# Performance work log

Measured on AMD Instinct MI355X. Metric: run time of the kernel, lower is better.

Reference implementation:

```python
import jax, jax.numpy as jnp
from jax import lax
import numpy as np

D_MODEL = 2048
BATCH = 4
SEQ = 8192
DEPTH = 4

GRID_W = 64
CTX_LEN = 256
HEAD_DIM = 128
ROPE_THETA = 10000.0

RET_HEADS = 4
RET_DIM = RET_HEADS * HEAD_DIM
RET_CHUNK = 128
SWA_HEADS = 6
SWA_KV_HEADS = 2
SWA_GROUP = SWA_HEADS // SWA_KV_HEADS
SWA_WINDOW = 128
SWA_BLOCK = 128
MLA_HEADS = 6
MLA_Q_RANK = 512
MLA_KV_RANK = 256
MLA_NOPE_DIM = 128
MLA_ROPE_DIM = 64
MLA_V_DIM = 128
MLA_Q_BLOCK = 128
MLA_SCALE = (MLA_NOPE_DIM + MLA_ROPE_DIM) ** -0.5

MIX_WIDTH = RET_DIM + SWA_HEADS * HEAD_DIM + MLA_HEADS * MLA_V_DIM
IN_SPLITS = (RET_DIM, RET_DIM, RET_DIM, RET_DIM,
             SWA_HEADS * HEAD_DIM, SWA_KV_HEADS * HEAD_DIM, SWA_KV_HEADS * HEAD_DIM,
             MLA_Q_RANK, MLA_KV_RANK, MLA_ROPE_DIM)
IN_WIDTH = 4 * RET_DIM + (SWA_HEADS + 2 * SWA_KV_HEADS) * HEAD_DIM + MLA_Q_RANK + MLA_KV_RANK + MLA_ROPE_DIM

D_FF = 5632
CONV_W = 3
N_MOD = 6
LN_EPS = 1e-5
RMS_EPS = 1e-6
NEG_INF = -1e30
DEEPNORM_ALPHA = (2 * DEPTH) ** 0.25
DEEPNORM_BETA = (8 * DEPTH) ** -0.25


def layer_norm(x, g, b):
    xf = x.astype(jnp.float32)
    mu = jnp.mean(xf, -1, keepdims=True)
    var = jnp.mean(jnp.square(xf - mu), -1, keepdims=True)
    return ((xf - mu) * lax.rsqrt(var + LN_EPS)).astype(x.dtype) * g + b


def rms_norm(x, g=None):
    xf = x.astype(jnp.float32)
    y = (xf * lax.rsqrt(jnp.mean(jnp.square(xf), -1, keepdims=True) + RMS_EPS)).astype(x.dtype)
    return y if g is None else y * g


def heads(t, n):
    return t.reshape(t.shape[:-1] + (n, t.shape[-1] // n))


def axial_rope_tables(n_tokens, dim):
    rows = n_tokens // GRID_W
    r, cc = jnp.meshgrid(jnp.arange(rows, dtype=jnp.float32), jnp.arange(GRID_W, dtype=jnp.float32), indexing="ij")
    r = r.reshape(-1)
    cc = cc.reshape(-1)
    n_freq = dim // 4
    inv = ROPE_THETA ** (-jnp.arange(n_freq, dtype=jnp.float32) / n_freq)
    ang_r = r[:, None] * inv
    ang_c = cc[:, None] * inv
    ang = jnp.concatenate([ang_r, ang_r, ang_c, ang_c], axis=-1)
    return jnp.cos(ang), jnp.sin(ang)


def apply_rope(x, cos, sin):
    nq = x.shape[-1] // 4
    xr = x.reshape(x.shape[:-1] + (2, 2, nq))
    rot = jnp.stack([-xr[..., 1, :], xr[..., 0, :]], axis=-2).reshape(x.shape)
    return x * cos[:, None, :].astype(x.dtype) + rot * sin[:, None, :].astype(x.dtype)


def retention_scan(q, k, v, log_gamma, state0):
    B, L, H, dk = q.shape
    dv = v.shape[-1]
    C = RET_CHUNK
    N = L // C
    dt = q.dtype
    qc = q.reshape(B, N, C, H, dk)
    kc = k.reshape(B, N, C, H, dk)
    vc = v.reshape(B, N, C, H, dv)
    pos = jnp.arange(C, dtype=jnp.float32)
    diff = pos[:, None] - pos[None, :]
    intra = jnp.where(diff >= 0, jnp.exp(log_gamma[:, None, None] * jnp.maximum(diff, 0.0)), 0.0).astype(dt)
    q_decay = jnp.exp(log_gamma[:, None] * (pos + 1.0)).astype(dt)
    k_decay = jnp.exp(log_gamma[:, None] * (C - 1.0 - pos)).astype(dt)
    chunk_decay = jnp.exp(log_gamma * C).astype(dt)[None, :, None, None]
    scores = jnp.einsum("bnihd,bnjhd->bnhij", qc, kc) * intra
    inner = jnp.einsum("bnhij,bnjhe->bnihe", scores, vc)
    kv = jnp.einsum("bnjhd,bnjhe,hj->nbhde", kc, vc, k_decay)

    def step(s, kv_n):
        return chunk_decay * s + kv_n, s

    s_final, s_in = lax.scan(step, state0, kv)
    cross = jnp.einsum("bnihd,nbhde,hi->bnihe", qc, s_in, q_decay)
    return (inner + cross).reshape(B, L, H, dv), s_final


def retention_bidir(q, k, v, lg_f, lg_b, s0_f, s0_b):
    out_f, s_f = retention_scan(q, k, v, lg_f, s0_f)
    out_b, s_b = retention_scan(q[:, ::-1], k[:, ::-1], v[:, ::-1], lg_b, s0_b)
    return out_f + out_b[:, ::-1], s_f, s_b


def softmax_with_sink(s, sink_kg):
    col = jnp.broadcast_to(sink_kg[:, :, None, None], s.shape[:-1] + (1,))
    p = jax.nn.softmax(jnp.concatenate([s, col], axis=-1), axis=-1)
    return p[..., :-1]


def swa_latent(q, k, v, k_ctx, v_ctx, sink_kg):
    B, L, H, d = q.shape
    Cb = SWA_BLOCK
    N = L // Cb
    qb = q.reshape(B, N, Cb, SWA_KV_HEADS, SWA_GROUP, d)

    def band(t):
        tp = jnp.pad(t, ((0, 0), (Cb, Cb), (0, 0), (0, 0))).reshape(B, N + 2, Cb, SWA_KV_HEADS, d)
        return jnp.concatenate([tp[:, :-2], tp[:, 1:-1], tp[:, 2:]], axis=2)

    kw, vw = band(k), band(v)
    scale = d ** -0.5
    s_loc = jnp.einsum("bnqkgd,bnskd->bnkgqs", qb, kw).astype(jnp.float32) * scale
    n_i = jnp.arange(N)[:, None, None]
    q_i = jnp.arange(Cb)[None, :, None]
    s_j = jnp.arange(3 * Cb)[None, None, :]
    key_pos = n_i * Cb + s_j - Cb
    valid = (jnp.abs(key_pos - (n_i * Cb + q_i)) <= SWA_WINDOW) & (key_pos >= 0) & (key_pos < L)
    s_loc = jnp.where(valid[None, :, None, None], s_loc, NEG_INF)
    s_ctx = jnp.einsum("bnqkgd,btkd->bnkgqt", qb, k_ctx).astype(jnp.float32) * scale
    p = softmax_with_sink(jnp.concatenate([s_loc, s_ctx], axis=-1), sink_kg).astype(v.dtype)
    out = (jnp.einsum("bnkgqs,bnskd->bnqkgd", p[..., :3 * Cb], vw)
           + jnp.einsum("bnkgqt,btkd->bnqkgd", p[..., 3 * Cb:], v_ctx))
    return out.reshape(B, L, H * d)


def swa_context(q, k, v, sink_kg):
    B, T, H, d = q.shape
    qg = q.reshape(B, T, SWA_KV_HEADS, SWA_GROUP, d)
    s = jnp.einsum("btkgd,bskd->bkgts", qg, k).astype(jnp.float32) * d ** -0.5
    p = softmax_with_sink(s, sink_kg).astype(v.dtype)
    return jnp.einsum("bkgts,bskd->btkgd", p, v).reshape(B, T, H * d)


def mla_project(cq, ckv, kr, q_norm, w_uq, kv_norm, w_ukv, cos, sin):
    B, L, _ = cq.shape
    q = (rms_norm(cq, q_norm) @ w_uq).reshape(B, L, MLA_HEADS, MLA_NOPE_DIM + MLA_ROPE_DIM)
    q_nope, q_rope = q[..., :MLA_NOPE_DIM], q[..., MLA_NOPE_DIM:]
    kv = (rms_norm(ckv, kv_norm) @ w_ukv).reshape(B, L, MLA_HEADS, MLA_NOPE_DIM + MLA_V_DIM)
    k_nope, v = kv[..., :MLA_NOPE_DIM], kv[..., MLA_NOPE_DIM:]
    k_rope = kr[:, :, None, :]
    if cos is not None:
        q_rope = apply_rope(q_rope, cos, sin)
        k_rope = apply_rope(k_rope, cos, sin)
    return q_nope, q_rope, k_nope, k_rope[:, :, 0], v


def mla_attend(q_nope, q_rope, k_nope, k_rope, v):
    s = (jnp.einsum("bqhd,bshd->bhqs", q_nope, k_nope)
         + jnp.einsum("bqhr,bsr->bhqs", q_rope, k_rope)).astype(jnp.float32) * MLA_SCALE
    p = jax.nn.softmax(s, axis=-1).astype(v.dtype)
    return jnp.einsum("bhqs,bshd->bqhd", p, v)


def mla_latent(qn, qr, kn, kr, v):
    B, L, H, _ = qn.shape
    N = L // MLA_Q_BLOCK

    def blocks(t):
        return jnp.moveaxis(t.reshape((B, N, MLA_Q_BLOCK) + t.shape[2:]), 1, 0)

    out = lax.map(lambda qs: mla_attend(qs[0], qs[1], kn, kr, v), (blocks(qn), blocks(qr)))
    return jnp.moveaxis(out, 0, 1).reshape(B, L, H * MLA_V_DIM)


def conv_ffn(h, w_up, conv_w, conv_b, w_down):
    L = h.shape[1]
    u, g = jnp.split(h @ w_up, 2, axis=-1)
    pad = CONV_W // 2
    gp = jnp.pad(g, ((0, 0), (pad, pad), (0, 0)))
    g = sum(gp[:, j:j + L] * conv_w[j] for j in range(CONV_W)) + conv_b
    return (jax.nn.silu(g) * u) @ w_down


def setup_inputs(seed: int = 0) -> dict:
    key = jax.random.key(seed)
    ks = jax.random.split(key, 24)
    f32 = jnp.float32

    def nrm(k, shape, scale):
        return jax.random.normal(k, shape, f32) * scale

    gam = 1.0 - 2.0 ** (-5.0 - np.arange(RET_HEADS))
    logit = jnp.asarray(np.log(gam / (1.0 - gam)), f32)
    return {
        "x": nrm(ks[0], (BATCH, SEQ, D_MODEL), 1.0),
        "c": nrm(ks[1], (BATCH, D_MODEL), 1.0),
        "ctx": nrm(ks[2], (BATCH, CTX_LEN, D_MODEL), 1.0),
        "c_ctx": nrm(ks[3], (D_MODEL,), 1.0),
        "ada_w": nrm(ks[4], (DEPTH, D_MODEL, N_MOD * D_MODEL), 0.5 * D_MODEL ** -0.5),
        "ada_b": nrm(ks[5], (DEPTH, N_MOD * D_MODEL), 0.02),
        "w_in": nrm(ks[6], (DEPTH, D_MODEL, IN_WIDTH), D_MODEL ** -0.5),
        "ret_decay_fwd": logit + nrm(ks[7], (DEPTH, RET_HEADS), 0.1),
        "ret_decay_bwd": logit + nrm(ks[8], (DEPTH, RET_HEADS), 0.1),
        "swa_sink": nrm(ks[9], (DEPTH, SWA_HEADS), 0.5),
        "mla_q_norm": 1.0 + nrm(ks[10], (DEPTH, MLA_Q_RANK), 0.02),
        "mla_w_uq": nrm(ks[11], (DEPTH, MLA_Q_RANK, MLA_HEADS * (MLA_NOPE_DIM + MLA_ROPE_DIM)), MLA_Q_RANK ** -0.5),
        "mla_kv_norm": 1.0 + nrm(ks[12], (DEPTH, MLA_KV_RANK), 0.02),
        "mla_w_ukv": nrm(ks[13], (DEPTH, MLA_KV_RANK, MLA_HEADS * (MLA_NOPE_DIM + MLA_V_DIM)), MLA_KV_RANK ** -0.5),
        "w_o": nrm(ks[14], (DEPTH, MIX_WIDTH, D_MODEL), DEEPNORM_BETA * MIX_WIDTH ** -0.5),
        "ln1_g": 1.0 + nrm(ks[15], (DEPTH, D_MODEL), 0.02),
        "ln1_b": nrm(ks[16], (DEPTH, D_MODEL), 0.02),
        "ffn_w_up": nrm(ks[17], (DEPTH, D_MODEL, 2 * D_FF), D_MODEL ** -0.5),
        "ffn_conv_w": nrm(ks[18], (DEPTH, CONV_W, D_FF), CONV_W ** -0.5),
        "ffn_conv_b": nrm(ks[19], (DEPTH, D_FF), 0.02),
        "ffn_w_down": nrm(ks[20], (DEPTH, D_FF, D_MODEL), DEEPNORM_BETA * D_FF ** -0.5),
        "ln2_g": 1.0 + nrm(ks[21], (DEPTH, D_MODEL), 0.02),
        "ln2_b": nrm(ks[22], (DEPTH, D_MODEL), 0.02),
    }


def reference(x, c, ctx, c_ctx, ada_w, ada_b, w_in, ret_decay_fwd, ret_decay_bwd, swa_sink,
              mla_q_norm, mla_w_uq, mla_kv_norm, mla_w_ukv, w_o, ln1_g, ln1_b,
              ffn_w_up, ffn_conv_w, ffn_conv_b, ffn_w_down, ln2_g, ln2_b):
    B, L, _ = x.shape
# ... rest of the reference not shown
```

## Files before the change

kernel.hip:

```cpp
#include <hip/hip_runtime.h>
#include <cstdio>
#include <cstdint>

#define LAS __attribute__((address_space(3)))
typedef unsigned short bf16_t;
typedef short bf16x8 __attribute__((ext_vector_type(8)));
typedef short s16x4 __attribute__((ext_vector_type(4)));
typedef float f32x4 __attribute__((ext_vector_type(4)));
typedef float f32x16 __attribute__((ext_vector_type(16)));
typedef unsigned u32x4 __attribute__((ext_vector_type(4)));
typedef unsigned u32x2 __attribute__((ext_vector_type(2)));

#ifndef MK_ONE_LAUNCH
#define MK_ONE_LAUNCH 1
#endif

constexpr int D = 2048, NB = 4, SEQ = 8192, DEPTH = 4, CTXL = 256;
constexpr int NLAT = NB * SEQ, NCTX = NB * CTXL, NROWS = NLAT + NCTX;
constexpr int INW = 4160, INWP = 4352, DFF = 5632, DFF2 = 11264;
constexpr int QUPW = 1152, QUPWP = 1280, KVUPW = 1536;
constexpr int NMOD = 6, MODW = NMOD * D;
constexpr float LN_EPS = 1e-5f, RMS_EPS = 1e-6f;
constexpr float ALPHA = 1.6817928305074292f;
constexpr float KSCALE = 0.08838834764831845f;
// ... 358 lines not shown
#pragma unroll
                        for (int n = 0; n < 2; ++n) s += (acc[ai][bj][m][n][0] + acc[ai][bj][m][n][1]) + (acc[ai][bj][m][n][2] + acc[ai][bj][m][n][3]);
            if (s == 123456.789f) MIX[0] = (bf16_t)1; return; }
        const int pmg = chunk < 0 ? u.pm : (u.pm < 64 ? 64 * chunk + u.pm : 128 + (u.pm - 64));
        const int row0 = pmg * BM + wr * 64 + fr;
#pragma unroll
        for (int ai = 0; ai < 2; ++ai)
#pragma unroll
            for (int m = 0; m < 4; ++m) { bf16_t* rp = MIX + (size_t)(row0 + ai * HALF + m * 16) * D + u.pn * BM + wc * 32 + 8 * fq;
#pragma unroll
                for (int bj = 0; bj < 2; ++bj) { const f32x4 v0 = acc[ai][bj][m][0], v1 = acc[ai][bj][m][1];
                    u32x4 w; w[0] = cvtpk(v0[0], v0[1]); w[1] = cvtpk(v0[2], v0[3]); w[2] = cvtpk(v1[0], v1[1]); w[3] = cvtpk(v1[2], v1[3]);
                    *(u32x4*)(rp + bj * HALF) = w; } }
    }
};
struct EpiUpConv {
    bf16_t* ACTc; float* SB; const float* cw; const float* cb; int chunk;
    static __device__ __forceinline__ float lane_prev(float x) { return __builtin_bit_cast(float, __builtin_amdgcn_update_dpp(0, __builtin_bit_cast(int, x), 0x121, 0xf, 0xf, false)); }
    static __device__ __forceinline__ float lane_next(float x) { return __builtin_bit_cast(float, __builtin_amdgcn_update_dpp(0, __builtin_bit_cast(int, x), 0x12f, 0xf, 0xf, false)); }
    __device__ __forceinline__ void operator()(const f32x4 (&acc)[2][2][4][2], const Unit& u, int wr, int wc, int fr, int fq) const {
        asm volatile("" : "+v"(fr), "+v"(fq));
        const int lpm = u.pm < 128 ? u.pm - 64 * chunk : 64 + (u.pm - 128);
        const int f0 = u.pn * 128 + wc * 32 + 8 * fq;
        f32x4 w0[2], w1[2], w2[2], bb[2];
#pragma unroll
        for (int n = 0; n < 2; ++n) { w0[n] = *(const f32x4*)(cw + f0 + 4 * n); w1[n] = *(const f32x4*)(cw + DFF + f0 + 4 * n); w2[n] = *(const f32x4*)(cw + 2 * DFF + f0 + 4 * n); bb[n] = *(const f32x4*)(cb + f0 + 4 * n); }
#pragma unroll
        for (int ai = 0; ai < 2; ++ai) {
            const int rg = lpm * BM + ai * HALF + wr * 64;
            const int smask = rg < FCH_LAT ? (SEQ - 1) : (CTXL - 1);
            const bool seq_first = (rg & smask) == 0, seq_last = ((rg + 63) & smask) == smask;
#pragma unroll
            for (int m = 0; m < 4; ++m) {
                u32x4 ow;
#pragma unroll
                for (int n = 0; n < 2; ++n) {
                    f32x4 gp, gn;
#pragma unroll
                    for (int e = 0; e < 4; ++e) {
                        const float pa_ = lane_prev(acc[ai][1][m][n][e]), pb_ = m > 0 ? lane_prev(acc[ai][1][m > 0 ? m - 1 : 0][n][e]) : 0.f;
                        const float na_ = lane_next(acc[ai][1][m][n][e]), nb_ = m < 3 ? lane_next(acc[ai][1][m < 3 ? m + 1 : 3][n][e]) : 0.f;
                        gp[e] = fr > 0 ? pa_ : pb_; gn[e] = fr < 15 ? na_ : nb_;
                    }
                    const f32x4 gc = acc[ai][1][m][n], uu = acc[ai][0][m][n];
                    const f32x4 z = w0[n] * gp + w1[n] * gc + w2[n] * gn + bb[n];
                    ow[2 * n] = cvtpk(silu_f(z[0]) * uu[0], silu_f(z[1]) * uu[1]); ow[2 * n + 1] = cvtpk(silu_f(z[2]) * uu[2], silu_f(z[3]) * uu[3]);
                    if (m == 0 && fr == 0) { float* sp = SB + ((size_t)(0 * NGRP + (rg >> 6)) * 3) * DFF + f0 + 4 * n; *(f32x4*)(sp + 2 * DFF) = gc; if (!seq_first) { *(f32x4*)sp = z; *(f32x4*)(sp + DFF) = uu; } }
                    if (m == 3 && fr == 15) { float* sp = SB + ((size_t)(1 * NGRP + (rg >> 6)) * 3) * DFF + f0 + 4 * n; *(f32x4*)(sp + 2 * DFF) = gc; if (!seq_last) { *(f32x4*)sp = z; *(f32x4*)(sp + DFF) = uu; } }
                }
                *(u32x4*)(ACTc + (size_t)(rg + 16 * m + fr) * DFF + f0) = ow;
            }
            asm volatile("" ::: "memory");
        }
    }
};
}

#define SBAR() __builtin_amdgcn_sched_barrier(0)
__device__ __forceinline__ int crow(int r, int hi) { return (r & 3) + 8 * (r >> 2) + 4 * hi; }
template <int DQK> __device__ __forceinline__ int kswz(int row, int cb) {
    if (DQK == 128) return row * 256 + (cb ^ ((row & 15) << 4));
    return row * 384 + (cb ^ (((row >> 1) & 7) << 4));
}
__device__ __forceinline__ int v_st(int k, int c) { const int kk = (k & ~0xC) | ((k & 4) << 1) | ((k & 8) >> 1); return ((kk >> 3) * 4 + (c >> 5)) * 512 + ((kk & 7) * 32 + (c & 31)) * 2; }
__device__ __forceinline__ int v_rd_base(int lane) { return ((lane & 3) << 3) | (((lane >> 2) & 3) << 6) | (((lane >> 4) & 1) << 5) | (((lane >> 5) & 1) << 8); }
constexpr int v_rd_off(int d0, int ks, int half) { return d0 * 512 + ks * 4096 + half * 2048; }
template <int OFF> __device__ __forceinline__ s16x4 tr_read(int vb) {
    s16x4 r; asm volatile("ds_read_b64_tr_b16 %0, %1 offset:%2" : "=&v"(r) : "v"(vb), "i"(OFF) : "memory"); return r;
}
#define PKLH(L, H) (bf16x8){L[0], L[1], L[2], L[3], H[0], H[1], H[2], H[3]}
template <int D0> __device__ __forceinline__ void pv_one(f32x16& od, int vb, bf16x8 pa0, bf16x8 pa1, bf16x8 pa2, bf16x8 pa3) {
    const s16x4 l0 = tr_read<v_rd_off(D0, 0, 0)>(vb), h0 = tr_read<v_rd_off(D0, 0, 1)>(vb), l1 = tr_read<v_rd_off(D0, 1, 0)>(vb), h1 = tr_read<v_rd_off(D0, 1, 1)>(vb);
    const s16x4 l2 = tr_read<v_rd_off(D0, 2, 0)>(vb), h2 = tr_read<v_rd_off(D0, 2, 1)>(vb), l3 = tr_read<v_rd_off(D0, 3, 0)>(vb), h3 = tr_read<v_rd_off(D0, 3, 1)>(vb);
    asm volatile("s_waitcnt lgkmcnt(0)" ::: "memory"); SBAR();
    od = __builtin_amdgcn_mfma_f32_32x32x16_bf16(pa0, PKLH(l0, h0), od, 0, 0, 0);
    od = __builtin_amdgcn_mfma_f32_32x32x16_bf16(pa1, PKLH(l1, h1), od, 0, 0, 0);
    od = __builtin_amdgcn_mfma_f32_32x32x16_bf16(pa2, PKLH(l2, h2), od, 0, 0, 0);
    od = __builtin_amdgcn_mfma_f32_32x32x16_bf16(pa3, PKLH(l3, h3), od, 0, 0, 0);
}
__device__ __forceinline__ void pv_d0(f32x16* o, int vb, bf16x8 pa0, bf16x8 pa1, bf16x8 pa2, bf16x8 pa3) {
    pv_one<0>(o[0], vb, pa0, pa1, pa2, pa3); pv_one<1>(o[1], vb, pa0, pa1, pa2, pa3); pv_one<2>(o[2], vb, pa0, pa1, pa2, pa3); pv_one<3>(o[3], vb, pa0, pa1, pa2, pa3);
}
template <int DQK> __device__ __forceinline__ void qkt(f32x16& p0, f32x16& p1, const char* Ks, const bf16x8* qr, int r32, int hi) {
    p0 = f32x16{}; p1 = f32x16{};
#pragma unroll
    for (int d0 = 0; d0 < DQK / 16; ++d0) { const int cb = (d0 * 16 + hi * 8) * 2;
        const bf16x8 b0 = *reinterpret_cast<const bf16x8*>(Ks + kswz<DQK>(r32, cb));
        const bf16x8 b1 = *reinterpret_cast<const bf16x8*>(Ks + kswz<DQK>(32 + r32, cb));
        p0 = __builtin_amdgcn_mfma_f32_32x32x16_bf16(b0, qr[d0], p0, 0, 0, 0);
        p1 = __builtin_amdgcn_mfma_f32_32x32x16_bf16(b1, qr[d0], p1, 0, 0, 0); }
}
#define PK4(P, BASE, OUT) do { const unsigned a0_ = cvtpk(P[BASE + 0], P[BASE + 1]), a1_ = cvtpk(P[BASE + 2], P[BASE + 3]);   \
    const unsigned b0_ = cvtpk(P[BASE + 4], P[BASE + 5]), b1_ = cvtpk(P[BASE + 6], P[BASE + 7]);                              \
    auto r0_ = __builtin_amdgcn_permlane32_swap(a0_, b0_, false, false); auto r1_ = __builtin_amdgcn_permlane32_swap(a1_, b1_, false, false); \
    u32x4 w_ = {r0_[0], r1_[0], r0_[1], r1_[1]}; OUT = *reinterpret_cast<bf16x8*>(&w_); } while (0)

template <int SC1000> struct SmC { };
constexpr float THR = 8.f;
__device__ __forceinline__ void partialSM(f32x16& p0, f32x16& p1, float& m_reg, float& mn, float& alpha, const float C, const float thr_raw) {
    float pmax = p0[0];
#pragma unroll
    for (int r = 1; r < 16; ++r) pmax = fmaxf(pmax, p0[r]);
#pragma unroll
    for (int r = 0; r < 16; ++r) pmax = fmaxf(pmax, p1[r]);
    { auto rr = __builtin_amdgcn_permlane32_swap(__float_as_uint(pmax), __float_as_uint(pmax), false, false);
      pmax = fmaxf(__uint_as_float(rr[0]), __uint_as_float(rr[1])); }
    if (__builtin_expect(__all(pmax - m_reg <= thr_raw), 1)) { mn = m_reg; alpha = 1.f; }
    else { mn = fmaxf(m_reg, pmax); alpha = __builtin_amdgcn_exp2f((m_reg - mn) * C); m_reg = mn; }
    const float mnC = -mn * C;
#pragma unroll
    for (int r = 0; r < 16; ++r) p0[r] = fmaf(p0[r], C, mnC);
#pragma unroll
    for (int r = 0; r < 16; ++r) p1[r] = fmaf(p1[r], C, mnC);
#pragma unroll
    for (int r = 0; r < 16; ++r) p0[r] = __builtin_amdgcn_exp2f(p0[r]);
}
__device__ __forceinline__ void finishSM(f32x16& p0, f32x16& p1, float alpha, float& l_reg, bf16x8& pa0, bf16x8& pa1, bf16x8& pa2, bf16x8& pa3) {
#pragma unroll
    for (int r = 0; r < 16; ++r) p1[r] = __builtin_amdgcn_exp2f(p1[r]);
    float ps = 0;
#pragma unroll
    for (int r = 0; r < 16; ++r) ps += p0[r];
#pragma unroll
    for (int r = 0; r < 16; ++r) ps += p1[r];
    { auto rr = __builtin_amdgcn_permlane32_swap(__float_as_uint(ps), __float_as_uint(ps), false, false);
      ps = __uint_as_float(rr[0]) + __uint_as_float(rr[1]); }
    l_reg = l_reg * alpha + ps;
    PK4(p0, 0, pa0); PK4(p0, 8, pa1); PK4(p1, 0, pa2); PK4(p1, 8, pa3);
}

constexpr int KVBLK = 64;
struct AttnArgs {
    const bf16_t* Q; int ldq;
    const bf16_t* K; int ldk;
    const bf16_t* KR; int ldkr;
    const bf16_t* V; int ldv;
    bf16_t* O; int ldo;
    int nt;
    int seg0_tiles, seg0_row, seg1_row;
    int qpos0;
    int masked;
    float sink_l2; int has_sink;
    float C;
};
template <int DQK>
__device__ __forceinline__ void attn_body(const AttnArgs& a, char* lds) {
    constexpr int SHM_V = KVBLK * 128 * 2, SHM_K = KVBLK * DQK * 2;
    const int tid = otid(), wid = tid >> 6, lane = tid & 63, r32 = lane & 31, hi = lane >> 5;
    char* V_lds = lds; char* K_lds = lds + 2 * SHM_V;
    float* ws = (float*)(lds + 2 * SHM_V + 2 * SHM_K) + wid * 64; float* li_l = ws; float* al_l = ws + 32;
    float m_reg = -1e30f, l_reg = 0; f32x16 o[4] = {}; bf16x8 qr[DQK / 16];
    const float C = a.C, thr_raw = THR * LOG2E / a.C;
    const bf16_t* Qw = a.Q + (long)(wid * 32 + r32) * a.ldq + hi * 8;
#pragma unroll
    for (int d0 = 0; d0 < DQK / 16; ++d0) qr[d0] = *reinterpret_cast<const bf16x8*>(Qw + d0 * 16);
    const int sr = tid >> 4, sc = (tid & 15) * 8, vst0 = v_st(sr, sc), vst1 = v_st(32 + sr, sc);
    const int kst0 = kswz<DQK>(sr, sc * 2), kst1 = kswz<DQK>(32 + sr, sc * 2);
    const int sr2 = tid >> 3, sc2 = (tid & 7) * 8, kst2 = (DQK == 192) ? kswz<DQK>(sr2, 256 + sc2 * 2) : 0;
    const int vb0 = (int)(uintptr_t)V_lds + v_rd_base(lane);
    bf16x8 vs0, vs1, ks0, ks1, ks2;
    __syncthreads();
#define TILE_ROW(j) ((j) < a.seg0_tiles ? a.seg0_row + 64 * (j) : ((a.masked && (unsigned)(a.qpos0 - 128 + 64 * ((j) - a.seg0_tiles)) >= (unsigned)SEQ) ? a.seg0_row : a.seg1_row + 64 * ((j) - a.seg0_tiles)))
#define SLOAD(j) do { const long kr_ = TILE_ROW(j); \
    vs0 = *reinterpret_cast<const bf16x8*>(a.V + (kr_ + sr) * a.ldv + sc); vs1 = *reinterpret_cast<const bf16x8*>(a.V + (kr_ + 32 + sr) * a.ldv + sc); \
    ks0 = *reinterpret_cast<const bf16x8*>(a.K + (kr_ + sr) * a.ldk + sc); ks1 = *reinterpret_cast<const bf16x8*>(a.K + (kr_ + 32 + sr) * a.ldk + sc); \
    if (DQK == 192) ks2 = *reinterpret_cast<const bf16x8*>(a.KR + (kr_ + sr2) * a.ldkr + sc2); } while (0)
#define SWRITE(b) do { *(bf16x8*)(V_lds + (b) * SHM_V + vst0) = vs0; *(bf16x8*)(V_lds + (b) * SHM_V + vst1) = vs1; \
    *(bf16x8*)(K_lds + (b) * SHM_K + kst0) = ks0; *(bf16x8*)(K_lds + (b) * SHM_K + kst1) = ks1; \
    if (DQK == 192) *(bf16x8*)(K_lds + (b) * SHM_K + kst2) = ks2; } while (0)
#define SWAIT() asm volatile("s_waitcnt vmcnt(0)" ::: "memory")
#define RESC(al) do { if (__any((al) < 1.f)) { if (hi == 0) al_l[r32] = (al); asm volatile("s_waitcnt lgkmcnt(0)" ::: "memory"); \
    _Pragma("unroll") for (int d = 0; d < 4; ++d) _Pragma("unroll") for (int r = 0; r < 16; ++r) o[d][r] *= al_l[crow(r, hi)]; } } while (0)
#define MASK(P0, P1, j) do { if (a.masked && (j) >= a.seg0_tiles) { const int kp0_ = a.qpos0 - 128 + 64 * ((j) - a.seg0_tiles), qp_ = a.qpos0 + wid * 32 + r32; \
// ... 24 lines not shown
    float rli[16];
#pragma unroll
    for (int r = 0; r < 16; ++r) rli[r] = __builtin_amdgcn_rcpf(li_l[crow(r, hi)]);
    __syncthreads();
    { unsigned short* stg = (unsigned short*)(lds + wid * 8704);
#pragma unroll
      for (int r = 0; r < 16; ++r) { const int orow = crow(r, hi);
#pragma unroll
          for (int d0 = 0; d0 < 4; ++d0) stg[orow * 136 + d0 * 32 + r32] = (unsigned short)(cvtpk(o[d0][r] * rli[r], 0.f) & 0xffffu); }
      asm volatile("s_waitcnt lgkmcnt(0)" ::: "memory");
      bf16_t* Ow = a.O + (long)(wid * 32) * a.ldo;
#pragma unroll
      for (int i = 0; i < 8; ++i) { const int q = lane + 64 * i, row = q >> 4, c8 = (q & 15) * 8;
          *(u32x4*)(Ow + (long)row * a.ldo + c8) = *(const u32x4*)(stg + row * 136 + c8); } }
#undef TILE_ROW
#undef SLOAD
#undef SWRITE
#undef SWAIT
#undef RESC
#undef MASK
}

__device__ __forceinline__ int ret_row0(int bb, int n) { return n == 32 ? NLAT + bb * CTXL : bb * SEQ + n * 256; }
__device__ __forceinline__ float log2_sigmoid(float x) { return -log1pf(__expf(-x)) * LOG2E; }

__device__ __forceinline__ void ret_kv_unit(const bf16_t* PROJ, float* KVS, int bb, int h, int n, float lgf2, float lgb2, char* lds) {
    const int tid = otid(), wid = tid >> 6, lane = tid & 63, r32 = lane & 31, hi = lane >> 5;
    const int dir = wid >> 2, ablk = wid & 3;
    const int sr = tid >> 4, sc = (tid & 15) * 8, vst0 = v_st(sr, sc), vst1 = v_st(32 + sr, sc);
    const long R0 = ret_row0(bb, n);
    const bf16_t* Kg = PROJ + R0 * INW + 512 + h * 128; const bf16_t* Vg = PROJ + R0 * INW + 1024 + h * 128;
    const int vbK = (int)(uintptr_t)lds + dir * 16384 + v_rd_base(lane) + ablk * 512;
    const int vbV = (int)(uintptr_t)lds + 32768 + v_rd_base(lane);
    f32x16 acc[4] = {};
    u32x4 kq[2]; bf16x8 vq[2];
#pragma unroll
    for (int i = 0; i < 2; ++i) { const int j = sr + 32 * i; kq[i] = *reinterpret_cast<const u32x4*>(Kg + (long)j * INW + sc); vq[i] = *reinterpret_cast<const bf16x8*>(Vg + (long)j * INW + sc); }
    for (int t = 0; t < 4; ++t) {
        __syncthreads();
#pragma unroll
        for (int i = 0; i < 2; ++i) {
            const int j = 64 * t + sr + 32 * i;
            const u32x4 kv = kq[i];
            const bf16x8 vv = vq[i];
            const float kf = __builtin_amdgcn_exp2f(lgf2 * (float)(255 - j)), kb = __builtin_amdgcn_exp2f(lgb2 * (float)j);
            u32x4 wf, wb;
#pragma unroll
            for (int e = 0; e < 4; ++e) { const float lo = bflo(kv[e]), hh = bfhi(kv[e]); wf[e] = cvtpk(lo * kf, hh * kf); wb[e] = cvtpk(lo * kb, hh * kb); }
            const int vo = i ? vst1 : vst0;
            *(u32x4*)(lds + vo) = wf; *(u32x4*)(lds + 16384 + vo) = wb; *(bf16x8*)(lds + 32768 + vo) = vv;
        }
        if (t < 3) {
#pragma unroll
            for (int i = 0; i < 2; ++i) { const int j = 64 * (t + 1) + sr + 32 * i; kq[i] = *reinterpret_cast<const u32x4*>(Kg + (long)j * INW + sc); vq[i] = *reinterpret_cast<const bf16x8*>(Vg + (long)j * INW + sc); }
        }
        __syncthreads();
#define RKV_STEP(KS) do { \
        const s16x4 al_ = tr_read<v_rd_off(0, KS, 0)>(vbK), ah_ = tr_read<v_rd_off(0, KS, 1)>(vbK); \
        const s16x4 l0_ = tr_read<v_rd_off(0, KS, 0)>(vbV), h0_ = tr_read<v_rd_off(0, KS, 1)>(vbV), l1_ = tr_read<v_rd_off(1, KS, 0)>(vbV), h1_ = tr_read<v_rd_off(1, KS, 1)>(vbV); \
        const s16x4 l2_ = tr_read<v_rd_off(2, KS, 0)>(vbV), h2_ = tr_read<v_rd_off(2, KS, 1)>(vbV), l3_ = tr_read<v_rd_off(3, KS, 0)>(vbV), h3_ = tr_read<v_rd_off(3, KS, 1)>(vbV); \
        asm volatile("s_waitcnt lgkmcnt(0)" ::: "memory"); SBAR(); \
        const bf16x8 af_ = PKLH(al_, ah_); \
        acc[0] = __builtin_amdgcn_mfma_f32_32x32x16_bf16(af_, PKLH(l0_, h0_), acc[0], 0, 0, 0); \
        acc[1] = __builtin_amdgcn_mfma_f32_32x32x16_bf16(af_, PKLH(l1_, h1_), acc[1], 0, 0, 0); \
        acc[2] = __builtin_amdgcn_mfma_f32_32x32x16_bf16(af_, PKLH(l2_, h2_), acc[2], 0, 0, 0); \
        acc[3] = __builtin_amdgcn_mfma_f32_32x32x16_bf16(af_, PKLH(l3_, h3_), acc[3], 0, 0, 0); } while (0)
        RKV_STEP(0); RKV_STEP(1); RKV_STEP(2); RKV_STEP(3);
#undef RKV_STEP
    }
    float* outp = KVS + ((((size_t)bb * 4 + h) * 2 + dir) * 33 + n) * 16384;
#pragma unroll
    for (int r = 0; r < 16; ++r) { const int dk = 32 * ablk + crow(r, hi);
#pragma unroll
        for (int d = 0; d < 4; ++d) outp[dk * 128 + 32 * d + r32] = acc[d][r]; }
}

__device__ __forceinline__ void ret_scan(const float* KVS, bf16_t* SIN, const float* dec_f, const float* dec_b, int gtid, int gthreads) {
    for (int it = gtid; it < NB * 4 * 2 * 4096; it += gthreads) {
        const int e4 = it & 4095, dir = (it >> 12) & 1, h = (it >> 13) & 3, bb = it >> 15;
        const float lg2 = log2_sigmoid(dir ? dec_b[h] : dec_f[h]); const float cd = __builtin_amdgcn_exp2f(lg2 * 256.0f);
        const size_t base = ((((size_t)bb * 4 + h) * 2 + dir) * 33) * 16384 + (size_t)e4 * 4;
        f32x4 s = *(const f32x4*)(KVS + base + (size_t)32 * 16384);
        *(u32x2*)(SIN + base + (size_t)32 * 16384) = (u32x2){0u, 0u};
        f32x4 kva[8], kvb[8];
#define SCAN_N(i) (dir ? 31 - (i) : (i))
#define SCAN_LOAD(KV, NB) do { _Pragma("unroll") for (int q = 0; q < 8; ++q) KV[q] = *(const f32x4*)(KVS + base + (size_t)SCAN_N((NB) * 8 + q) * 16384); } while (0)
#define SCAN_FOLD(KV, NB) do { _Pragma("unroll") for (int q = 0; q < 8; ++q) { st_bf16x4(SIN + base + (size_t)SCAN_N((NB) * 8 + q) * 16384, s); s = s * cd + KV[q]; } } while (0)
        SCAN_LOAD(kva, 0);
        SCAN_LOAD(kvb, 1); SBAR(); SCAN_FOLD(kva, 0);
        SCAN_LOAD(kva, 2); SBAR(); SCAN_FOLD(kvb, 1);
        SCAN_LOAD(kvb, 3); SBAR(); SCAN_FOLD(kva, 2);
        SCAN_FOLD(kvb, 3);
#undef SCAN_N
#undef SCAN_LOAD
#undef SCAN_FOLD
    }
}

__device__ __forceinline__ void ret_out_unit(const bf16_t* PROJ, const bf16_t* SIN, bf16_t* Y, int bb, int h, int n, float lgf2, float lgb2, char* lds) {
    const int tid = otid(), wid = tid >> 6, lane = tid & 63, r32 = lane & 31, hi = lane >> 5;
    const int sr = tid >> 4, sc = (tid & 15) * 8, vst0 = v_st(sr, sc), vst1 = v_st(32 + sr, sc);
    const int kst0 = kswz<128>(sr, sc * 2), kst1 = kswz<128>(32 + sr, sc * 2);
    const long R0 = ret_row0(bb, n);
    const bf16_t* Qg = PROJ + R0 * INW + h * 128; const bf16_t* Kg = Qg + 512; const bf16_t* Vg = Qg + 1024; const bf16_t* Gg = Qg + 1536;
    char* K_lds = lds; char* V_lds = lds + 16384;
    const int vb0 = (int)(uintptr_t)V_lds + v_rd_base(lane);
    bf16x8 qr[8];
    const bf16_t* Qw = Qg + (long)(wid * 32 + r32) * INW + hi * 8;
#pragma unroll
    for (int d0 = 0; d0 < 8; ++d0) qr[d0] = *reinterpret_cast<const bf16x8*>(Qw + d0 * 16);
    f32x16 o[4] = {};
    const int iq = wid * 32 + r32;
    const bf16_t* S0 = SIN + ((((size_t)bb * 4 + h) * 2) * 33 + n) * 16384;
    bf16x8 kq[2], vq[2];
#pragma unroll
    for (int i = 0; i < 2; ++i) { const int j = sr + 32 * i; kq[i] = *reinterpret_cast<const bf16x8*>(Kg + (long)j * INW + sc); vq[i] = *reinterpret_cast<const bf16x8*>(Vg + (long)j * INW + sc); }
    for (int t = 0; t < 4; ++t) {
        __syncthreads();
#pragma unroll
        for (int i = 0; i < 2; ++i) { *(bf16x8*)(K_lds + (i ? kst1 : kst0)) = kq[i]; *(bf16x8*)(V_lds + (i ? vst1 : vst0)) = vq[i]; }
        if (t < 3) {
#pragma unroll
            for (int i = 0; i < 2; ++i) { const int j = 64 * (t + 1) + sr + 32 * i; kq[i] = *reinterpret_cast<const bf16x8*>(Kg + (long)j * INW + sc); vq[i] = *reinterpret_cast<const bf16x8*>(Vg + (long)j * INW + sc); }
        } else if (n != 32) {
#pragma unroll
            for (int i = 0; i < 2; ++i) vq[i] = *reinterpret_cast<const bf16x8*>(S0 + (sr + 32 * i) * 128 + sc);
        }
        __syncthreads();
        f32x16 p0, p1; qkt<128>(p0, p1, K_lds, qr, r32, hi);
#pragma unroll
        for (int r = 0; r < 16; ++r) {
            const int d0 = iq - (64 * t + crow(r, hi)), d1 = d0 - 32;
            const float m0 = d0 > 0 ? __builtin_amdgcn_exp2f(lgf2 * (float)d0) : (d0 < 0 ? __builtin_amdgcn_exp2f(lgb2 * (float)(-d0)) : 2.0f);
            const float m1 = d1 > 0 ? __builtin_amdgcn_exp2f(lgf2 * (float)d1) : (d1 < 0 ? __builtin_amdgcn_exp2f(lgb2 * (float)(-d1)) : 2.0f);
            p0[r] *= m0; p1[r] *= m1;
        }
        bf16x8 pa0, pa1, pa2, pa3; PK4(p0, 0, pa0); PK4(p0, 8, pa1); PK4(p1, 0, pa2); PK4(p1, 8, pa3);
        pv_d0(o, vb0, pa0, pa1, pa2, pa3);
    }
    if (n != 32) {
#pragma unroll
        for (int s4 = 0; s4 < 4; ++s4) {
            const int dir = s4 >> 1, ts = s4 & 1;
            const float qd = dir ? __builtin_amdgcn_exp2f(lgb2 * (float)(256 - iq)) : __builtin_amdgcn_exp2f(lgf2 * (float)(iq + 1));
            __syncthreads();
#pragma unroll
            for (int i = 0; i < 2; ++i) *(bf16x8*)(V_lds + (i ? vst1 : vst0)) = vq[i];
            if (s4 < 3) { const int d2 = (s4 + 1) >> 1, t2 = (s4 + 1) & 1; const bf16_t* Sn = S0 + (size_t)d2 * 33 * 16384;
#pragma unroll
                for (int i = 0; i < 2; ++i) vq[i] = *reinterpret_cast<const bf16x8*>(Sn + (64 * t2 + sr + 32 * i) * 128 + sc); }
            bf16x8 qs[4];
#pragma unroll
            for (int k = 0; k < 4; ++k) { const u32x4 w = *reinterpret_cast<const u32x4*>(&qr[4 * ts + k]); u32x4 x;
#pragma unroll
                for (int e = 0; e < 4; ++e) x[e] = cvtpk(bflo(w[e]) * qd, bfhi(w[e]) * qd);
                qs[k] = *reinterpret_cast<bf16x8*>(&x); }
            __syncthreads();
            pv_d0(o, vb0, qs[0], qs[1], qs[2], qs[3]);
        }
    }
    __syncthreads();
    { unsigned short* stg = (unsigned short*)(lds + wid * 8704);
#pragma unroll
      for (int r = 0; r < 16; ++r) {
          float ss = (o[0][r] * o[0][r] + o[1][r] * o[1][r]) + (o[2][r] * o[2][r] + o[3][r] * o[3][r]);
          ss += __shfl_xor(ss, 1); ss += __shfl_xor(ss, 2); ss += __shfl_xor(ss, 4); ss += __shfl_xor(ss, 8); ss += __shfl_xor(ss, 16);
          const float rn = 1.0f / sqrtf(ss * (1.0f / 128.0f) + RMS_EPS);
#pragma unroll
          for (int d = 0; d < 4; ++d) stg[crow(r, hi) * 136 + 32 * d + r32] = (unsigned short)(cvtpk(o[d][r] * rn, 0.f) & 0xffffu);
      }
      asm volatile("s_waitcnt lgkmcnt(0)" ::: "memory");
#pragma unroll
      for (int i = 0; i < 8; ++i) { const int q = lane + 64 * i, row = q >> 4, c8 = (q & 15) * 8;
          const u32x4 gw = *(const u32x4*)(Gg + (long)(wid * 32 + row) * INW + c8);
          const u32x4 xw = *(const u32x4*)(stg + row * 136 + c8);
          u32x4 ow;
#pragma unroll
          for (int e = 0; e < 4; ++e) ow[e] = cvtpk(silu_f(bflo(gw[e])) * bflo(xw[e]), silu_f(bfhi(gw[e])) * bfhi(xw[e]));
// ... 217 lines not shown
    for (int l = 0; l < DEPTH; ++l) {
        const bool last = (l == DEPTH - 1);
        const int nMfull = last ? 128 : 132;
        lcur = l;

        PH_BEGIN(2)
        for (int rep_ = 0; rep_ < NREP(0); ++rep_) { pg8::Gemm gm{H, wl + W_IN, D, D}; pg8::TileOrder S; S.init(132, INWP / 256, G, bid, -1);
          pg8::EpiProj E{PROJ, RS, thc, ths, tmc, tms};
          pg8::gemm_phase<pg8::EpiProj, pg8::TileOrder>(ldsl, gm, S, E); }
        PH_END

        PH_BEGIN(3)
        if (SUB(0)) for (int rep_ = 0; rep_ < NREP(1); ++rep_) { pg8::Gemm gm{PROJ + 3328, wl + W_UQ, INW, 512}; pg8::TileOrder S; S.init(132, QUPWP / 256, G, bid, -1);
          pg8::EpiQup E{QUP, RS, tmc, tms};
          pg8::gemm_phase<pg8::EpiQup, pg8::TileOrder>(ldsl, gm, S, E); }
        if (SUB(1)) for (int rep_ = 0; rep_ < NREP(2); ++rep_) { pg8::Gemm gm{PROJ + 3840, wl + W_UKV, INW, 256}; pg8::TileOrder S; S.init(132, KVUPW / 256, G, (G == 256) ? ((bid + 104) & 255) : bid, -1);
          pg8::EpiKvup E{KVUP, RS};
          pg8::gemm_phase<pg8::EpiKvup, pg8::TileOrder>(ldsl, gm, S, E); }
        if (SUB(2)) for (int rep_ = 0; rep_ < NREP(3); ++rep_) for (int u = (G == 256) ? ((bid + 80) & 255) : bid; u < NB * 4 * 33; u += G) {
            const int n = u % 33, h = (u / 33) & 3, bb = u / 132;
            const float lgf2 = log2_sigmoid(SM[SM_DECF + l * 4 + h]), lgb2 = log2_sigmoid(SM[SM_DECB + l * 4 + h]);
            ret_kv_unit(PROJ, KVS, bb, h, n, lgf2, lgb2, lds);
        }
        PH_END

        PH_BEGIN(4)
        if (SUB(3)) for (int rep_ = 0; rep_ < NREP(4); ++rep_) ret_scan(KVS, SIN, SM + SM_DECF + l * 4, SM + SM_DECB + l * 4, gtid, gthreads);
        if (SUB(4)) for (int rep_ = 0; rep_ < NREP(5); ++rep_) {
            const int nun = last ? 768 : 792;
            for (int u = bid; u < nun; u += G) {
                AttnArgs a;
                int bb, h, qrow;
                if (u < 768) { const int rnd = u / G, w_ = u % G; const int bh = (G == 256) ? (rnd * 8 + (w_ & 7)) : (u >> 5); const int qb = (G == 256) ? (w_ >> 3) : (u & 31); h = bh % 6; bb = bh / 6; qrow = bb * SEQ + qb * 256; a.nt = 132; a.seg0_tiles = 128; a.seg0_row = bb * SEQ; a.seg1_row = NLAT + bb * CTXL; }
                else { const int v = u - 768; h = v % 6; bb = v / 6; qrow = NLAT + bb * CTXL; a.nt = 4; a.seg0_tiles = 4; a.seg0_row = NLAT + bb * CTXL; a.seg1_row = a.seg0_row; }
                a.Q = QUP + (size_t)qrow * QUPW + h * 192; a.ldq = QUPW;
                a.K = KVUP + h * 256; a.ldk = KVUPW; a.KR = PROJ + 4096; a.ldkr = INW; a.V = KVUP + h * 256 + 128; a.ldv = KVUPW;
                a.O = Y + (size_t)qrow * D + 1280 + h * 128; a.ldo = D;
                a.qpos0 = 0; a.masked = 0; a.sink_l2 = 0.f; a.has_sink = 0; a.C = 0.07216878364870323f * LOG2E;
                attn_body<192>(a, lds);
            }
        }
        if (SUB(5)) for (int rep_ = 0; rep_ < NREP(6); ++rep_) {
            const int nun = last ? 768 : 792;
            for (int u = bid; u < nun; u += G) {
                AttnArgs a;
                int bb, h, qrow;
                if (u < 768) { const int rnd = u / G, w_ = u % G; const int bh = (G == 256) ? (rnd * 8 + (w_ & 7)) : (u >> 5); const int qb = (G == 256) ? (w_ >> 3) : (u & 31); h = bh % 6; bb = bh / 6; qrow = bb * SEQ + qb * 256; a.nt = 12; a.seg0_tiles = 4; a.seg0_row = NLAT + bb * CTXL; a.seg1_row = bb * SEQ + qb * 256 - 128; a.qpos0 = qb * 256; a.masked = 1; }
                else { const int v = u - 768; h = v % 6; bb = v / 6; qrow = NLAT + bb * CTXL; a.nt = 4; a.seg0_tiles = 4; a.seg0_row = NLAT + bb * CTXL; a.seg1_row = a.seg0_row; a.qpos0 = 0; a.masked = 0; }
                const int kvh = h / 3;
                a.Q = PROJ + (size_t)qrow * INW + 2048 + h * 128; a.ldq = INW;
                a.K = PROJ + 2816 + kvh * 128; a.ldk = INW; a.KR = a.K; a.ldkr = INW; a.V = PROJ + 3072 + kvh * 128; a.ldv = INW;
                a.O = Y + (size_t)qrow * D + 512 + h * 128; a.ldo = D;
                a.sink_l2 = SM[SM_SINK + l * 6 + h] * LOG2E; a.has_sink = 1; a.C = KSCALE * LOG2E;
                attn_body<128>(a, lds);
            }
        }
        PH_END

        PH_BEGIN(5)
        for (int rep_ = 0; rep_ < NREP(7); ++rep_) for (int u = bid; u < NB * 4 * 33; u += G) {
            const int n = u % 33, h = (u / 33) & 3, bb = u / 132;
            if (last && n == 32) continue;
            const float lgf2 = log2_sigmoid(SM[SM_DECF + l * 4 + h]), lgb2 = log2_sigmoid(SM[SM_DECB + l * 4 + h]);
            ret_out_unit(PROJ, SIN, Y, bb, h, n, lgf2, lgb2, lds);
        }
        PH_END

        PH_BEGIN(6)
        for (int rep_ = 0; rep_ < NREP(10); ++rep_) { pg8::Gemm gm{Y, wl + W_O, D, D}; pg8::TileOrder S; S.init(nMfull, D / 256, G, bid, -1);
          pg8::EpiMix E{MIX, -1, rep_ + 1 < NREP(10)};
          pg8::gemm_phase<pg8::EpiMix, pg8::TileOrder>(ldsl, gm, S, E); }
        PH_END

        PH_BEGIN(7)
        ln_phase(XH, MIX, (float*)nullptr, XH, H, SM + SM_LN1G + l * D, SM + SM_LN1B + l * D, modl + 2 * D, modl + 4 * D, modl + 3 * D, last ? NLAT : NROWS, bid, G, lds);
        PH_END

#define FFN_UP(cc, nMc, skn, ski) for (int rep_ = 0; rep_ < NREP(8); ++rep_) { pg8::Gemm gm{H, wl + W_UP, D, D}; pg8::TileOrder S; S.init(nMc, DFF2 / 256, G, bid, cc, skn, ski); \
              pg8::EpiUpConv E{cc ? ACT1 : ACT0, SB, SM + SM_CONVW + (size_t)l * 3 * DFF, SM + SM_CONVB + (size_t)l * DFF, cc}; pg8::gemm_phase<pg8::EpiUpConv, pg8::TileOrder>(ldsl, gm, S, E); }
#define FFN_DOWN(cc, nMc) for (int rep_ = 0; rep_ < NREP(11); ++rep_) { pg8::Gemm gm{cc ? ACT1 : ACT0, wl + W_DN, DFF, DFF}; pg8::TileOrder S; S.init(nMc, D / 256, G, bid, -1); \
              pg8::EpiMix E{MIX, cc, rep_ + 1 < NREP(11)}; pg8::gemm_phase<pg8::EpiMix, pg8::TileOrder>(ldsl, gm, S, E); }
#define FFN_FIX(ACTc, nrows) { \
                const float* cw = SM + SM_CONVW + (size_t)l * 3 * DFF; \
                const int ngr = (nrows) / 64, nit = 2 * ngr * (DFF / 4); \
                for (int it0 = gtid; it0 < nit; it0 += 3 * gthreads) {              \
                    f32x4 zp[3], gn[3], wv[3], uv[3]; int row_[3], f_[3]; bool ok_[3]; \
                    _Pragma("unroll") for (int q = 0; q < 3; ++q) { const int it = it0 + q * gthreads; ok_[q] = it < nit; const int itc = ok_[q] ? it : 0; \
                        const int f = (itc % (DFF / 4)) * 4, gk = itc / (DFF / 4), kind = gk / ngr, gi = gk % ngr; \
                        const int rg = gi * 64, smask = rg < FCH_LAT ? (SEQ - 1) : (CTXL - 1); \
                        const bool edge = kind ? (((rg + 63) & smask) == smask) : ((rg & smask) == 0); ok_[q] = ok_[q] && !edge; \
                        const int gnb = edge ? gi : (kind ? gi + 1 : gi - 1); \
                        const float* sp = SB + ((size_t)(kind * NGRP + gi) * 3) * DFF + f; \
                        const float* np_ = SB + ((size_t)((1 - kind) * NGRP + gnb) * 3 + 2) * DFF + f; \
                        zp[q] = *(const f32x4*)sp; uv[q] = *(const f32x4*)(sp + DFF); gn[q] = *(const f32x4*)np_; wv[q] = *(const f32x4*)(cw + (kind ? 2 * DFF : 0) + f); \
                        row_[q] = rg + (kind ? 63 : 0); f_[q] = f; } \
                    SBAR(); \
                    _Pragma("unroll") for (int q = 0; q < 3; ++q) if (ok_[q]) { const f32x4 z = zp[q] + wv[q] * gn[q]; const f32x4 uu = uv[q]; \
                        u32x2 ow; ow[0] = cvtpk(silu_f(z[0]) * uu[0], silu_f(z[1]) * uu[1]); ow[1] = cvtpk(silu_f(z[2]) * uu[2], silu_f(z[3]) * uu[3]); \
                        *(u32x2*)((ACTc) + (size_t)row_[q] * DFF + f_[q]) = ow; } } }
        {
            const int nM0 = last ? 64 : 68, rows0 = last ? FCH_LAT : FCH_ROWS;
            const int skn = last ? 0 : 32;
            PH_BEGIN(8)
            FFN_UP(0, nM0, 0, 0)
            PH_END
            PH_BEGIN(9)
            FFN_FIX(ACT0, rows0)
            PH_END
            PH_BEGIN(10)
            FFN_DOWN(0, nM0)
            FFN_UP(1, 64, skn, 8)
            PH_END
            PH_BEGIN(11)
            FFN_FIX(ACT1, FCH_LAT)
            PH_END
            PH_BEGIN(12)
            FFN_DOWN(1, 64)
            PH_END
        }
#undef FFN_UP
#undef FFN_DOWN
#undef FFN_FIX

        PH_BEGIN(13)
        { const float* modn = MOD + (size_t)(last ? l : l + 1) * 5 * MODW;
          ln_phase(XH, MIX, last ? p.out : (float*)nullptr, XH, last ? (bf16_t*)nullptr : H, SM + SM_LN2G + l * D, SM + SM_LN2B + l * D, modl + 5 * D, modn + D, modn, last ? NLAT : NROWS, bid, G, lds); }
        PH_END
    }
#undef PH_BEGIN
#undef PH_END
}

constexpr int N_PHASES = 2 + DEPTH * 12;

extern "C" void kernel_launch(void* const* d_in, const int* in_sizes, int n_in, void* d_out, int out_size, void* d_ws, size_t ws_size, hipStream_t stream) {
    static int grid = 0;
    if (grid == 0) {
        if (n_in != 23 || in_sizes[0] != NLAT * D || out_size != NLAT * D || ws_size < WS_END) {
            fprintf(stderr, "kernel_launch: unexpected shapes: n_in %d in0 %d out %d ws %zu (need %zu)\n", n_in, n_in > 0 ? in_sizes[0] : -1, out_size, ws_size, (size_t)WS_END); grid = -1; return; }
        int dev = 0, cus = 0, per_cu = 0;
        if (hipGetDevice(&dev) != hipSuccess || hipDeviceGetAttribute(&cus, hipDeviceAttributeMultiprocessorCount, dev) != hipSuccess) { fprintf(stderr, "kernel_launch: device query failed\n"); grid = -1; return; }
        if (hipFuncSetAttribute((const void*)fwd_kernel, hipFuncAttributeMaxDynamicSharedMemorySize, LDS_BYTES) != hipSuccess) { fprintf(stderr, "kernel_launch: hipFuncSetAttribute failed\n"); grid = -1; return; }
        if (hipOccupancyMaxActiveBlocksPerMultiprocessor(&per_cu, (const void*)fwd_kernel, 512, LDS_BYTES) != hipSuccess || per_cu < 1) {
            fprintf(stderr, "kernel_launch: occupancy query reports %d workgroups per CU\n", per_cu); (void)hipGetLastError(); grid = -1; return; }
        grid = cus;
    }
    if (grid < 0) return;
    if (hipMemsetAsync((char*)d_ws + WS_CTL, 0, CTL_BYTES, stream) != hipSuccess) { fprintf(stderr, "kernel_launch: memset failed\n"); return; }
    Params p{};
    for (int i = 0; i < 23; ++i) p.in[i] = (const float*)d_in[i];
    p.out = (float*)d_out; p.ws = (unsigned char*)d_ws; p.pad = 0;
#if MK_ONE_LAUNCH
    p.ph_lo = 0; p.ph_hi = N_PHASES; p.bar_region = 0;
    hipLaunchKernelGGL(fwd_kernel, dim3(grid), dim3(512), LDS_BYTES, stream, p);
#else
    for (int g = 0; g < N_PHASES; ++g) { p.ph_lo = g; p.ph_hi = g + 1; p.bar_region = 0;
        hipLaunchKernelGGL(fwd_kernel, dim3(grid), dim3(512), LDS_BYTES, stream, p); }
#endif
    const hipError_t le = hipPeekAtLastError();
    if (le != hipSuccess) fprintf(stderr, "kernel_launch: launch failed: %s\n", hipGetErrorName(le));
}
```

Before: 18.20 ms.

## Reschedule QK^T LDS loads, simplify retention scan and FFN conv fix-up loops

In the QK^T helper, all K fragments are loaded from LDS up front and sched_group_barrier hints interleave the LDS reads with the MFMAs, keeping a configurable number of reads in flight. The retention cross-chunk scan drops its hand-interleaved double-buffered load/fold with explicit barriers for a plain per-block loop. The FFN conv edge fix-up loop drops its three-way batched loads for a simple one-item-per-thread loop. The QK^T change targets latency hiding in attention, while the two simplifications remove manual prefetching and may expose more memory latency in those small phases.

Measured after the change: 18.09 ms. About the same (-0.6%).

```diff
diff --git a/kernel.hip b/kernel.hip
--- a/kernel.hip
+++ b/kernel.hip
@@ -464,13 +464,24 @@
     pv_one<0>(o[0], vb, pa0, pa1, pa2, pa3); pv_one<1>(o[1], vb, pa0, pa1, pa2, pa3); pv_one<2>(o[2], vb, pa0, pa1, pa2, pa3); pv_one<3>(o[3], vb, pa0, pa1, pa2, pa3);
 }
 template <int DQK> __device__ __forceinline__ void qkt(f32x16& p0, f32x16& p1, const char* Ks, const bf16x8* qr, int r32, int hi) {
+    constexpr int NS = DQK / 16;
     p0 = f32x16{}; p1 = f32x16{};
-#pragma unroll
-    for (int d0 = 0; d0 < DQK / 16; ++d0) { const int cb = (d0 * 16 + hi * 8) * 2;
-        const bf16x8 b0 = *reinterpret_cast<const bf16x8*>(Ks + kswz<DQK>(r32, cb));
-        const bf16x8 b1 = *reinterpret_cast<const bf16x8*>(Ks + kswz<DQK>(32 + r32, cb));
-        p0 = __builtin_amdgcn_mfma_f32_32x32x16_bf16(b0, qr[d0], p0, 0, 0, 0);
-        p1 = __builtin_amdgcn_mfma_f32_32x32x16_bf16(b1, qr[d0], p1, 0, 0, 0); }
+    bf16x8 b0[NS], b1[NS];
+#pragma unroll
+    for (int d0 = 0; d0 < NS; ++d0) { const int cb = (d0 * 16 + hi * 8) * 2;
+        b0[d0] = *reinterpret_cast<const bf16x8*>(Ks + kswz<DQK>(r32, cb));
+        b1[d0] = *reinterpret_cast<const bf16x8*>(Ks + kswz<DQK>(32 + r32, cb)); }
+#pragma unroll
+    for (int d0 = 0; d0 < NS; ++d0) {
+        p0 = __builtin_amdgcn_mfma_f32_32x32x16_bf16(b0[d0], qr[d0], p0, 0, 0, 0);
+        p1 = __builtin_amdgcn_mfma_f32_32x32x16_bf16(b1[d0], qr[d0], p1, 0, 0, 0); }
+#ifndef QKT_AHEAD
+#define QKT_AHEAD 2
+#endif
+    __builtin_amdgcn_sched_group_barrier(0x100, 2 * QKT_AHEAD, 0);
+#pragma unroll
+    for (int d0 = 0; d0 < NS - QKT_AHEAD; ++d0) { __builtin_amdgcn_sched_group_barrier(0x008, 2, 0); __builtin_amdgcn_sched_group_barrier(0x100, 2, 0); }
+    __builtin_amdgcn_sched_group_barrier(0x008, 2 * QKT_AHEAD, 0);
 }
 #define PK4(P, BASE, OUT) do { const unsigned a0_ = cvtpk(P[BASE + 0], P[BASE + 1]), a1_ = cvtpk(P[BASE + 2], P[BASE + 3]);   \
     const unsigned b0_ = cvtpk(P[BASE + 4], P[BASE + 5]), b1_ = cvtpk(P[BASE + 6], P[BASE + 7]);                              \
@@ -661,18 +672,14 @@
         const size_t base = ((((size_t)bb * 4 + h) * 2 + dir) * 33) * 16384 + (size_t)e4 * 4;
         f32x4 s = *(const f32x4*)(KVS + base + (size_t)32 * 16384);
         *(u32x2*)(SIN + base + (size_t)32 * 16384) = (u32x2){0u, 0u};
-        f32x4 kva[8], kvb[8];
-#define SCAN_N(i) (dir ? 31 - (i) : (i))
-#define SCAN_LOAD(KV, NB) do { _Pragma("unroll") for (int q = 0; q < 8; ++q) KV[q] = *(const f32x4*)(KVS + base + (size_t)SCAN_N((NB) * 8 + q) * 16384); } while (0)
-#define SCAN_FOLD(KV, NB) do { _Pragma("unroll") for (int q = 0; q < 8; ++q) { st_bf16x4(SIN + base + (size_t)SCAN_N((NB) * 8 + q) * 16384, s); s = s * cd + KV[q]; } } while (0)
-        SCAN_LOAD(kva, 0);
-        SCAN_LOAD(kvb, 1); SBAR(); SCAN_FOLD(kva, 0);
-        SCAN_LOAD(kva, 2); SBAR(); SCAN_FOLD(kvb, 1);
-        SCAN_LOAD(kvb, 3); SBAR(); SCAN_FOLD(kva, 2);
-        SCAN_FOLD(kvb, 3);
-#undef SCAN_N
-#undef SCAN_LOAD
-#undef SCAN_FOLD
+        for (int nb = 0; nb < 4; ++nb) {
+            f32x4 kv[8];
+#pragma unroll
+            for (int q = 0; q < 8; ++q) { const int n = dir ? 31 - (nb * 8 + q) : nb * 8 + q; kv[q] = *(const f32x4*)(KVS + base + (size_t)n * 16384); }
+#pragma unroll
+            for (int q = 0; q < 8; ++q) { const int n = dir ? 31 - (nb * 8 + q) : nb * 8 + q;
+                st_bf16x4(SIN + base + (size_t)n * 16384, s); s = s * cd + kv[q]; }
+        }
     }
 }
 
@@ -1056,22 +1063,17 @@
               pg8::EpiMix E{MIX, cc, rep_ + 1 < NREP(11)}; pg8::gemm_phase<pg8::EpiMix, pg8::TileOrder>(ldsl, gm, S, E); }
 #define FFN_FIX(ACTc, nrows) { \
                 const float* cw = SM + SM_CONVW + (size_t)l * 3 * DFF; \
-                const int ngr = (nrows) / 64, nit = 2 * ngr * (DFF / 4); \
-                for (int it0 = gtid; it0 < nit; it0 += 3 * gthreads) {              \
-                    f32x4 zp[3], gn[3], wv[3], uv[3]; int row_[3], f_[3]; bool ok_[3]; \
-                    _Pragma("unroll") for (int q = 0; q < 3; ++q) { const int it = it0 + q * gthreads; ok_[q] = it < nit; const int itc = ok_[q] ? it : 0; \
-                        const int f = (itc % (DFF / 4)) * 4, gk = itc / (DFF / 4), kind = gk / ngr, gi = gk % ngr; \
-                        const int rg = gi * 64, smask = rg < FCH_LAT ? (SEQ - 1) : (CTXL - 1); \
-                        const bool edge = kind ? (((rg + 63) & smask) == smask) : ((rg & smask) == 0); ok_[q] = ok_[q] && !edge; \
-                        const int gnb = edge ? gi : (kind ? gi + 1 : gi - 1); \
-                        const float* sp = SB + ((size_t)(kind * NGRP + gi) * 3) * DFF + f; \
-                        const float* np_ = SB + ((size_t)((1 - kind) * NGRP + gnb) * 3 + 2) * DFF + f; \
-                        zp[q] = *(const f32x4*)sp; uv[q] = *(const f32x4*)(sp + DFF); gn[q] = *(const f32x4*)np_; wv[q] = *(const f32x4*)(cw + (kind ? 2 * DFF : 0) + f); \
-                        row_[q] = rg + (kind ? 63 : 0); f_[q] = f; } \
-                    SBAR(); \
-                    _Pragma("unroll") for (int q = 0; q < 3; ++q) if (ok_[q]) { const f32x4 z = zp[q] + wv[q] * gn[q]; const f32x4 uu = uv[q]; \
-                        u32x2 ow; ow[0] = cvtpk(silu_f(z[0]) * uu[0], silu_f(z[1]) * uu[1]); ow[1] = cvtpk(silu_f(z[2]) * uu[2], silu_f(z[3]) * uu[3]); \
-                        *(u32x2*)((ACTc) + (size_t)row_[q] * DFF + f_[q]) = ow; } } }
+                const int ngr = (nrows) / 64; \
+                for (int it = gtid; it < 2 * ngr * (DFF / 4); it += gthreads) { \
+                    const int f = (it % (DFF / 4)) * 4, gk = it / (DFF / 4), kind = gk / ngr, gi = gk % ngr; \
+                    const int rg = gi * 64, smask = rg < FCH_LAT ? (SEQ - 1) : (CTXL - 1); \
+                    const bool edge = kind ? (((rg + 63) & smask) == smask) : ((rg & smask) == 0); \
+                    if (edge) continue; \
+                    const float* sp = SB + ((size_t)(kind * NGRP + gi) * 3) * DFF + f; \
+                    const float* np_ = SB + ((size_t)((1 - kind) * NGRP + (kind ? gi + 1 : gi - 1)) * 3 + 2) * DFF + f; \
+                    const f32x4 z = *(const f32x4*)sp + *(const f32x4*)(cw + (kind ? 2 * DFF : 0) + f) * *(const f32x4*)np_; const f32x4 uu = *(const f32x4*)(sp + DFF); \
+                    u32x2 ow; ow[0] = cvtpk(silu_f(z[0]) * uu[0], silu_f(z[1]) * uu[1]); ow[1] = cvtpk(silu_f(z[2]) * uu[2], silu_f(z[3]) * uu[3]); \
+                    *(u32x2*)((ACTc) + (size_t)(rg + (kind ? 63 : 0)) * DFF + f) = ow; } }
         {
             const int nM0 = last ? 64 : 68, rows0 = last ? FCH_LAT : FCH_ROWS;
             const int skn = last ? 0 : 32;
```
